# Kernel tuning notes

Measured on AMD Instinct MI355X. Metric: run time of the kernel, lower is better.

Reference implementation:

```python
import math, functools
import jax, jax.numpy as jnp
from jax import lax
import numpy as np


D_MODEL = 1024
BATCH = 8
SEQ = 4096
DEPTH = 2

GRID_W = 64
CTX_LEN = 256
EPS = 1e-6
ROPE_BASE = 10000.0
N_MOD = 6
F32 = jnp.float32
RET_HEADS = 4
RET_DK = 64
RET_DV = 128
RET_QK = RET_HEADS * RET_DK
RET_WIDTH = RET_HEADS * RET_DV
RET_CHUNK = 128
S5_WIDTH = D_MODEL - RET_WIDTH
S5_GROUP = 16
S5_GROUPS = S5_WIDTH // S5_GROUP
S5_STATE = 64
AB_CUTS = (RET_QK, 2 * RET_QK, 2 * RET_QK + RET_WIDTH, 2 * RET_QK + RET_WIDTH + S5_WIDTH)
AB_IN = 2 * RET_QK + 2 * RET_WIDTH + S5_WIDTH
HG_HEADS = 8
HG_DK = D_MODEL // HG_HEADS
HG_DV = D_MODEL // HG_HEADS
HG_CHUNK = 32
D_FF = 4 * D_MODEL
N_EVEN = (DEPTH + 1) // 2
N_ODD = DEPTH // 2


def _rmsnorm(x, g):
    xf = x.astype(F32)
    y = xf * lax.rsqrt(jnp.mean(jnp.square(xf), axis=-1, keepdims=True) + EPS)
    return (y * g.astype(F32)).astype(x.dtype)


def _head_rms(o):
    return o * lax.rsqrt(jnp.mean(jnp.square(o), axis=-1, keepdims=True) + EPS)


def _modulate(h, shift, scale):
    return h * (1.0 + scale) + shift


def _adaln(cond, w, b, n):
    return jnp.split(jax.nn.silu(cond) @ w + b, n, axis=-1)


def _sqrelu_mlp(h, w1, w2):
    return jnp.square(jax.nn.relu(h @ w1)) @ w2


def _flip(t, rev):
    return t[:, ::-1] if rev else t


def _split_heads(t, d):
    return t.astype(F32).reshape(t.shape[0], t.shape[1], -1, d)


def _grid_rope(n_tok):
    rows = n_tok // GRID_W
    row = jnp.broadcast_to(jnp.arange(rows, dtype=F32)[:, None], (rows, GRID_W)).reshape(-1)
    col = jnp.broadcast_to(jnp.arange(GRID_W, dtype=F32)[None, :], (rows, GRID_W)).reshape(-1)
    n_freq = RET_DK // 4
    inv = ROPE_BASE ** (-jnp.arange(n_freq, dtype=F32) / n_freq)
    ang = jnp.concatenate([row[:, None] * inv, col[:, None] * inv], axis=-1)
    return jnp.cos(ang), jnp.sin(ang)


def _rope(t, cos, sin):
    half = t.shape[-1] // 2
    t1, t2 = t[..., :half], t[..., half:]
    cs, sn = cos[None, :, None, :], sin[None, :, None, :]
    return jnp.concatenate([t1 * cs - t2 * sn, t1 * sn + t2 * cs], axis=-1)


def _retention_chunks(q, k, v, log_gamma, s0):
    b, n, h, _ = q.shape
    dv = v.shape[-1]
    c = min(RET_CHUNK, n)
    nc = n // c
    rs = lambda t: jnp.moveaxis(t.reshape(b, nc, c, h, t.shape[-1]), 1, 0)
    qc, kc, vc = rs(q), rs(k), rs(v)
    pos = jnp.arange(c, dtype=F32)
    diff = pos[:, None] - pos[None, :]
    decay = jnp.where(diff >= 0, jnp.exp(jnp.maximum(diff, 0.0)[None] * log_gamma[:, None, None]), 0.0)
    q_dec = jnp.exp((pos[:, None] + 1.0) * log_gamma[None])
    k_dec = jnp.exp((c - 1.0 - pos)[:, None] * log_gamma[None])
    c_dec = jnp.exp(c * log_gamma)
    att = jnp.einsum('nbihd,nbjhd->nbhij', qc, kc) * decay
    o_intra = jnp.einsum('nbhij,nbjhe->nbihe', att, vc)

    def step(s, inp):
        qn, kn, vn = inp
        o = jnp.einsum('bihd,ih,bhde->bihe', qn, q_dec, s)
        s = c_dec[None, :, None, None] * s + jnp.einsum('bjhd,jh,bjhe->bhde', kn, k_dec, vn)
        return s, o

    s_end, o_inter = lax.scan(step, s0, (qc, kc, vc))
    out = jnp.moveaxis(o_intra + o_inter, 0, 1).reshape(b, n, h, dv)
    return out, s_end


def _retention_state(k, v, log_gamma):
    n = k.shape[1]
    w = jnp.exp((n - 1.0 - jnp.arange(n, dtype=F32))[:, None] * log_gamma[None])
    return jnp.einsum('blhd,lh,blhe->bhde', k, w, v)


def _s5_discretise(a_re, a_im, log_dt, b_re, b_im):
    a_re, a_im = a_re.astype(F32), a_im.astype(F32)
    dt = jnp.exp(log_dt.astype(F32))[:, None]
    mag = jnp.exp(a_re * dt)
    ang = a_im * dt
    ab_re, ab_im = mag * jnp.cos(ang), mag * jnp.sin(ang)
    nr, ni = ab_re - 1.0, ab_im
    den = jnp.square(a_re) + jnp.square(a_im)
    fr = (nr * a_re + ni * a_im) / den
    fi = (ni * a_re - nr * a_im) / den
    b_re, b_im = b_re.astype(F32), b_im.astype(F32)
    bb_re = fr[..., None] * b_re - fi[..., None] * b_im
    bb_im = fr[..., None] * b_im + fi[..., None] * b_re
    return ab_re, ab_im, bb_re, bb_im


def _complex_affine_combine(e1, e2):
    a1r, a1i, b1r, b1i = e1
    a2r, a2i, b2r, b2i = e2
    return (a2r * a1r - a2i * a1i,
            a2r * a1i + a2i * a1r,
            a2r * b1r - a2i * b1i + b2r,
            a2r * b1i + a2i * b1r + b2i)


def _s5_scan(u, ab_re, ab_im, bb_re, bb_im, h0_re, h0_im):
    n = u.shape[1]
    x_re = jnp.einsum('blgm,gpm->blgp', u, bb_re)
    x_im = jnp.einsum('blgm,gpm->blgp', u, bb_im)
    x_re = x_re.at[:, 0].add(ab_re * h0_re - ab_im * h0_im)
    x_im = x_im.at[:, 0].add(ab_re * h0_im + ab_im * h0_re)
    shape = (1, n) + ab_re.shape
    a_re = jnp.broadcast_to(ab_re, shape)
    a_im = jnp.broadcast_to(ab_im, shape)
    _, _, h_re, h_im = lax.associative_scan(_complex_affine_combine, (a_re, a_im, x_re, x_im), axis=1)
    return h_re, h_im


def _s5_readout(h_re, h_im, c_re, c_im):
    return (jnp.einsum('blgp,gmp->blgm', h_re, c_re.astype(F32))
            - jnp.einsum('blgp,gmp->blgm', h_im, c_im.astype(F32)))


def _hgrn_gates(raw, lb):
    log_f = jnp.log(lb + (1.0 - lb) * jax.nn.sigmoid(raw))
    k = (1.0 - lb) * jax.nn.sigmoid(-raw)
    return log_f, k


def _hgrn_chunks(q, k, v, log_f, s0):
    b, n, h, _ = q.shape
    dv = v.shape[-1]
    c = min(HG_CHUNK, n)
    nc = n // c
    rs = lambda t: jnp.moveaxis(t.reshape(b, nc, c, h, t.shape[-1]), 1, 0)
    qc, kc, vc, lf = rs(q), rs(k), rs(v), rs(log_f)
    cum = jnp.cumsum(lf, axis=2)
    tot = cum[:, :, -1:]
    q_in = qc * jnp.exp(cum)
    k_in = kc * jnp.exp(-cum)
    k_out = kc * jnp.exp(tot - cum)
    mask = jnp.tril(jnp.ones((c, c), dtype=bool))
    att = jnp.where(mask, jnp.einsum('nbihd,nbjhd->nbhij', q_in, k_in), 0.0)
    o_intra = jnp.einsum('nbhij,nbjhe->nbihe', att, vc)

    def step(s, inp):
        qn, kn, vn, dn = inp
        o = jnp.einsum('bihd,bhde->bihe', qn, s)
        s = jnp.exp(dn)[:, 0, :, :, None] * s + jnp.einsum('bjhd,bjhe->bhde', kn, vn)
        return s, o

    s_end, o_inter = lax.scan(step, s0, (q_in, k_out, vc, tot))
    out = jnp.moveaxis(o_intra + o_inter, 0, 1).reshape(b, n, h, dv)
    return out, s_end


def _hgrn_state(k, v, log_f):
    cum = jnp.cumsum(log_f, axis=1)
    w = jnp.exp(cum[:, -1:] - cum)
    return jnp.einsum('blhd,blhe->bhde', k * w, v)


def _retention_s5_mixer(xl, xc, cos, sin, w_in, w_out, ret_logit, a_re, a_im, log_dt, b_re, b_im,
                        c_re, c_im, d_skip, w_glu, b_glu, ctx_out):
    b, n, _ = xl.shape
    bc, nc_tok, _ = xc.shape
    k_scale = RET_DK ** -0.5
    ql, kl, vl, ul, gl = jnp.split(xl @ w_in, AB_CUTS, axis=-1)
    if ctx_out:
        qc, kc, vc, uc, gc = jnp.split(xc @ w_in, AB_CUTS, axis=-1)
        qc = _split_heads(qc, RET_DK)
    else:
        kc, vc, uc = jnp.split(xc @ w_in[:, RET_QK:AB_CUTS[3]], [RET_QK, RET_QK + RET_WIDTH], axis=-1)
    ql = _rope(_split_heads(ql, RET_DK), cos, sin)
    kl = _rope(_split_heads(kl, RET_DK), cos, sin) * k_scale
    vl = _split_heads(vl, RET_DV)
    kc = _split_heads(kc, RET_DK) * k_scale
    vc = _split_heads(vc, RET_DV)
    ul_g = ul.astype(F32).reshape(b, n, S5_GROUPS, S5_GROUP)
    uc_g = uc.astype(F32).reshape(bc, nc_tok, S5_GROUPS, S5_GROUP)
    log_gamma = jax.nn.log_sigmoid(ret_logit.astype(F32))
    ret_zero = jnp.zeros((bc, RET_HEADS, RET_DK, RET_DV), F32)
    s5_zero = jnp.zeros((bc, S5_GROUPS, S5_STATE), F32)
    ret_l, ret_c, s5_l, s5_c = [], [], [], []
    for d in range(2):
        f = functools.partial(_flip, rev=(d == 1))
        lg = log_gamma[d]
        if ctx_out:
            o, s_ret = _retention_chunks(f(qc), f(kc), f(vc), lg, ret_zero)
            ret_c.append(f(o))
        else:
            s_ret = _retention_state(f(kc), f(vc), lg)
        o, _ = _retention_chunks(f(ql), f(kl), f(vl), lg, s_ret)
        ret_l.append(f(o))
        disc = _s5_discretise(a_re[d], a_im[d], log_dt[d], b_re[d], b_im[d])
        hc_re, hc_im = _s5_scan(f(uc_g), *disc, s5_zero, s5_zero)
        if ctx_out:
            s5_c.append(f(_s5_readout(hc_re, hc_im, c_re[d], c_im[d])))
        hl_re, hl_im = _s5_scan(f(ul_g), *disc, hc_re[:, -1], hc_im[:, -1])
        s5_l.append(f(_s5_readout(hl_re, hl_im, c_re[d], c_im[d])))

    def merge(ret, s5, g, u):
        bb, nn = u.shape[0], u.shape[1]
        r = _head_rms(ret[0] + ret[1]).reshape(bb, nn, RET_WIDTH) * jax.nn.silu(g.astype(F32))
        y = (s5[0] + s5[1]).reshape(bb, nn, S5_WIDTH) + d_skip.astype(F32) * u.astype(F32)
        y = jax.nn.gelu(y)
        y = y * jax.nn.sigmoid(y @ w_glu + b_glu)
        return jnp.concatenate([r, y], axis=-1) @ w_out

    yl = merge(ret_l, s5_l, gl, ul).astype(xl.dtype)
    yc = merge(ret_c, s5_c, gc, uc).astype(xc.dtype) if ctx_out else None
    return yl, yc


def _hgrn2_mixer(xl, xc, w_in, w_out, lower_bound, norm_g, ctx_out):
    D = D_MODEL
    bc = xc.shape[0]
    ql, ffl, fbl, il, gl = jnp.split(xl @ w_in, 5, axis=-1)
    if ctx_out:
        qc, ffc, fbc, ic, gc = jnp.split(xc @ w_in, 5, axis=-1)
        qc = _split_heads(qc, HG_DK)
    else:
        ffc, fbc, ic = jnp.split(xc @ w_in[:, D:4 * D], 3, axis=-1)
    ql = _split_heads(ql, HG_DK)
    il = _split_heads(il, HG_DV)
    ic = _split_heads(ic, HG_DV)
    raw_l, raw_c = (ffl, fbl), (ffc, fbc)
    zero = jnp.zeros((bc, HG_HEADS, HG_DK, HG_DV), F32)
    out_l, out_c = [], []
    for d in range(2):
        f = functools.partial(_flip, rev=(d == 1))
        lb = lower_bound[d].reshape(HG_HEADS, HG_DK)
# ... rest of the reference not shown
```

## Files before the change

### kernel.hip

```cpp
#include <hip/hip_runtime.h>
#include <cstdio>
#include <cstdint>

namespace pg8 {
#define PG8_LAS __attribute__((address_space(3)))
typedef unsigned short bf16_t;
typedef short bf16x8 __attribute__((ext_vector_type(8)));
typedef float f32x4 __attribute__((ext_vector_type(4)));
typedef unsigned u32x4 __attribute__((ext_vector_type(4)));
constexpr int BM = 256, BK = 64, HALF = 128, HTB = HALF * BK * 2, STAGE_BYTES = 8 * HTB, NXCD = 8, WGM = 8;

__host__ __device__ __forceinline__ int lds_byte(int r, int c) { const int st = (r >> 4) * 2 + (c >> 5), rr = r & 15, cc = c & 31, ob = rr * 64 + cc * 2; return st * 1024 + (ob ^ (((ob >> 9) & 1) << 5)); }
__host__ __device__ __forceinline__ void stage_rc(int b, int& R, int& C) { const int st = b / 1024, sb = b % 1024, swz = sb ^ (((sb >> 9) & 1) << 5); R = (st >> 1) * 16 + swz / 64; C = (st & 1) * 32 + (swz % 64) / 2; }
__host__ __device__ __forceinline__ int perm32(int rho) { const int n = rho >> 4, i = rho & 15; return 8 * (i >> 2) + 4 * n + (i & 3); }

struct Unit { int pm, pn; };
struct Gemm { const bf16_t* A; const bf16_t* Bt; int M, N, K, lda, ldb; };

struct StaticOrder {
    int nM, nN, nwg, G, c;
    __host__ __device__ void init(int M, int N, int G_, int c_) { nM = M / BM; nN = N / BM; nwg = nM * nN; G = G_; c = c_; }
    __host__ __device__ bool next(int i, Unit& u) const {
        const long L = (long)i * G + c; if (L >= nwg) return false;
        int wgid = (int)L; { const int q = nwg / NXCD, r = nwg % NXCD, xcd = wgid % NXCD, off = wgid / NXCD; wgid = (xcd < r ? xcd * (q + 1) : r * (q + 1) + (xcd - r) * q) + off; }
// ... 570 lines not shown
__device__ __forceinline__ void s5_scan(const float* HL, bf16* UA, const f32x2* AB, int gw, int NGW, int lane) {
    for (int w = gw; w < 512; w += NGW) {
        const int b = w >> 6, g = (w >> 1) & 31, d = w & 1;
        f32x2 a32 = AB[(d * 32 + g) * 64 + lane];
#pragma unroll
        for (int i = 0; i < 5; ++i) a32 = cmul(a32, a32);
        f32x2 h = (f32x2){0.f, 0.f};
        const size_t rbase = (size_t)g * S5RP + b * 136;
#pragma unroll 1
        for (int s0 = 0; s0 < 136; s0 += 34) {
            f32x2 hl[34];
#pragma unroll
            for (int k = 0; k < 34; ++k) { const int s = s0 + k, c = d == 0 ? s : (s < 8 ? 7 - s : 143 - s); hl[k] = *(const f32x2*)(HL + (rbase + c) * 256 + d * 128 + lane * 2); }
#pragma unroll
            for (int k = 0; k < 34; ++k) { const int s = s0 + k, c = d == 0 ? s : (s < 8 ? 7 - s : 143 - s);
                *(unsigned*)(UA + (rbase + c) * S5K + 512 + d * 128 + lane * 2) = pk2(h.x, h.y);
                h = cmul(a32, h) + hl[k]; }
        }
    }
}

typedef short bf16x8_t __attribute__((ext_vector_type(8)));
__device__ __forceinline__ bf16x8_t frag_rm(const LAS unsigned char* T, int RS, int r0, int k0, int lane) { return *(const LAS bf16x8_t*)(T + (r0 + (lane & 15)) * RS + (k0 + 8 * (lane >> 4)) * 2); }
#define MFMA16(a, b, c) __builtin_amdgcn_mfma_f32_16x16x32_bf16((a), (b), (c), 0, 0, 0)
typedef short v4i16_t __attribute__((ext_vector_type(4)));
__device__ __forceinline__ bf16x8_t frag_tr(const LAS unsigned char* T, int RS, int k0, int n0, int lane) {
    const int g = lane >> 4, q = (lane & 15) >> 2, p = lane & 3;
    const LAS unsigned char* a = T + (k0 + 8 * g + q) * RS + (n0 + 4 * p) * 2;
    const v4i16_t lo = __builtin_amdgcn_ds_read_tr16_b64_v4i16((LAS v4i16_t*)a);
    const v4i16_t hi = __builtin_amdgcn_ds_read_tr16_b64_v4i16((LAS v4i16_t*)(a + 4 * RS));
    return (bf16x8_t){lo[0], lo[1], lo[2], lo[3], hi[0], hi[1], hi[2], hi[3]};
}
__device__ __forceinline__ bf16x8_t scale_frag(bf16x8_t f, float sc) {
    const v4u w = __builtin_bit_cast(v4u, f); float t[8]; unpack8(w, t);
    v4u o; o.x = pk2(t[0] * sc, t[1] * sc); o.y = pk2(t[2] * sc, t[3] * sc); o.z = pk2(t[4] * sc, t[5] * sc); o.w = pk2(t[6] * sc, t[7] * sc);
    return __builtin_bit_cast(bf16x8_t, o);
}
constexpr int RCH = 34;
__device__ __forceinline__ int ret_row0(int b, int s) { return s < 2 ? ML + b * CTXL + s * 128 : b * SEQL + (s - 2) * 128; }
__device__ __forceinline__ void stage_v(LAS unsigned char* Vs, const bf16* P0, int row0, int h, int tid) {
#pragma unroll
    for (int k = 0; k < 4; ++k) { const int c = tid + 512 * k, j = c >> 4, ch = c & 15;
        *(LAS v4u*)(Vs + j * 272 + ch * 16) = *(const v4u*)(P0 + (size_t)(row0 + j) * P0LD + 512 + h * 128 + ch * 8); }
}
__device__ __forceinline__ void ret_passA_item(LAS unsigned char* lds, int it, const bf16* P0, const float* ret_logit, bf16* ULOC) {
    int tid_ = threadIdx.x; asm volatile("" : "+v"(tid_)); const int tid = tid_, lane = tid & 63, w = tid >> 6, g4 = lane >> 4;
    const int bh = it / RCH, s = it - bh * RCH, b = bh >> 2, h = bh & 3, row0 = ret_row0(b, s);
    const float lgf = log2f(1.0f / (1.0f + expf(-ret_logit[h]))), lgb = log2f(1.0f / (1.0f + expf(-ret_logit[4 + h])));
    LAS unsigned char* Kf = lds; LAS unsigned char* Kb = lds + 18432; LAS unsigned char* Vs = lds + 36864;
#pragma unroll
    for (int k = 0; k < 2; ++k) { const int c = tid + 512 * k, j = c >> 3, ch = c & 7;
        const v4u wv = *(const v4u*)(P0 + (size_t)(row0 + j) * P0LD + 256 + h * 64 + ch * 8); float t[8]; unpack8(wv, t);
        const float sf = exp2f((float)(127 - j) * lgf), sb = exp2f((float)j * lgb);
        v4u of, ob; of.x = pk2(t[0] * sf, t[1] * sf); of.y = pk2(t[2] * sf, t[3] * sf); of.z = pk2(t[4] * sf, t[5] * sf); of.w = pk2(t[6] * sf, t[7] * sf);
        ob.x = pk2(t[0] * sb, t[1] * sb); ob.y = pk2(t[2] * sb, t[3] * sb); ob.z = pk2(t[4] * sb, t[5] * sb); ob.w = pk2(t[6] * sb, t[7] * sb);
        *(LAS v4u*)(Kf + j * 144 + ch * 16) = of; *(LAS v4u*)(Kb + j * 144 + ch * 16) = ob; }
    stage_v(Vs, P0, row0, h, tid);
    __syncthreads();
    f32x4 acc[2][4];
#pragma unroll
    for (int d = 0; d < 2; ++d)
#pragma unroll
        for (int dt = 0; dt < 4; ++dt) acc[d][dt] = (f32x4){0.f, 0.f, 0.f, 0.f};
#pragma unroll
    for (int ks = 0; ks < 4; ++ks) { const bf16x8_t vb = frag_tr(Vs, 272, 32 * ks, 16 * w, lane);
#pragma unroll
        for (int dt = 0; dt < 4; ++dt) { acc[0][dt] = MFMA16(frag_tr(Kf, 144, 32 * ks, 16 * dt, lane), vb, acc[0][dt]); acc[1][dt] = MFMA16(frag_tr(Kb, 144, 32 * ks, 16 * dt, lane), vb, acc[1][dt]); } }
    const int e = 16 * w + (lane & 15);
#pragma unroll
    for (int d = 0; d < 2; ++d)
#pragma unroll
        for (int dt = 0; dt < 4; ++dt) { v2u o; o.x = pk2(acc[d][dt][0], acc[d][dt][1]); o.y = pk2(acc[d][dt][2], acc[d][dt][3]);
            *(v2u*)(ULOC + ((size_t)((bh * 2 + d) * RCH + s) * 128 + e) * 64 + 16 * dt + 4 * g4) = o; }
    __syncthreads();
}
__device__ __forceinline__ void ret_scan(const bf16* ULOC, bf16* SIN, const float* ret_logit, int gt, int NT) {
    for (int idx = gt; idx < 64 * 2048; idx += NT) {
        const int bhd = idx >> 11, off = (idx & 2047) * 4, dir = bhd & 1, h = (bhd >> 1) & 3;
        const float g128 = exp2f(128.0f * log2f(1.0f / (1.0f + expf(-ret_logit[dir * 4 + h]))));
        const size_t base = (size_t)bhd * RCH * 8192 + off;
        v2u u[RCH];
#pragma unroll
        for (int k = 0; k < RCH; ++k) { const int s = dir == 0 ? k : (k < 2 ? 1 - k : 35 - k); u[k] = *(const v2u*)(ULOC + base + (size_t)s * 8192); }
        float st[4] = {0.f, 0.f, 0.f, 0.f};
#pragma unroll
        for (int k = 0; k < RCH; ++k) { const int s = dir == 0 ? k : (k < 2 ? 1 - k : 35 - k);
            v2u o; o.x = pg8::cvt_pk_bf16(st[0], st[1]); o.y = pg8::cvt_pk_bf16(st[2], st[3]); *(v2u*)(SIN + base + (size_t)s * 8192) = o;
            st[0] = g128 * st[0] + bflo(u[k].x); st[1] = g128 * st[1] + bfhi(u[k].x); st[2] = g128 * st[2] + bflo(u[k].y); st[3] = g128 * st[3] + bfhi(u[k].y); }
    }
}
__device__ __forceinline__ void ret_passC_item(LAS unsigned char* lds, int it, const bf16* P0, const float* ret_logit, const bf16* SIN, bf16* RZ) {
    int tid_ = threadIdx.x; asm volatile("" : "+v"(tid_)); const int tid = tid_, lane = tid & 63, w = tid >> 6, g4 = lane >> 4, l15 = lane & 15;
    const int bh = it / RCH, s = it - bh * RCH, b = bh >> 2, h = bh & 3, row0 = ret_row0(b, s);
    const float lgf = log2f(1.0f / (1.0f + expf(-ret_logit[h]))), lgb = log2f(1.0f / (1.0f + expf(-ret_logit[4 + h])));
    LAS unsigned char* Qs = lds; LAS unsigned char* Ks = lds + 18432; LAS unsigned char* SfT = lds + 36864; LAS unsigned char* SbT = lds + 55296; LAS unsigned char* Vs = lds + 73728;
    LAS unsigned char* Pm = lds + 108544;
#pragma unroll
    for (int k = 0; k < 2; ++k) { const int c = tid + 512 * k, j = c >> 3, ch = c & 7;
        *(LAS v4u*)(Qs + j * 144 + ch * 16) = *(const v4u*)(P0 + (size_t)(row0 + j) * P0LD + h * 64 + ch * 8);
        *(LAS v4u*)(Ks + j * 144 + ch * 16) = *(const v4u*)(P0 + (size_t)(row0 + j) * P0LD + 256 + h * 64 + ch * 8);
        *(LAS v4u*)(SfT + j * 144 + ch * 16) = *(const v4u*)(SIN + ((size_t)((bh * 2 + 0) * RCH + s) * 128 + j) * 64 + ch * 8);
        *(LAS v4u*)(SbT + j * 144 + ch * 16) = *(const v4u*)(SIN + ((size_t)((bh * 2 + 1) * RCH + s) * 128 + j) * 64 + ch * 8); }
    stage_v(Vs, P0, row0, h, tid);
    const int il = 16 * w + l15;
    const size_t row = (size_t)(row0 + il);
    v2u gatew[8];
#pragma unroll
    for (int t = 0; t < 8; ++t) gatew[t] = *(const v2u*)(P0 + row * P0LD + 1024 + h * 128 + 16 * t + 4 * g4);
    __syncthreads();
    f32x4 accO[8], accA[8];
#pragma unroll
    for (int t = 0; t < 8; ++t) { accO[t] = (f32x4){0.f, 0.f, 0.f, 0.f}; accA[t] = (f32x4){0.f, 0.f, 0.f, 0.f}; }
    { const float af = exp2f((float)(il + 1) * lgf), ab = exp2f((float)(128 - il) * lgb);
#pragma unroll
      for (int ks = 0; ks < 2; ++ks) { const bf16x8_t q = frag_rm(Qs, 144, 16 * w, 32 * ks, lane); const bf16x8_t qf = scale_frag(q, af), qb = scale_frag(q, ab);
#pragma unroll
          for (int t = 0; t < 8; ++t) { accA[t] = MFMA16(frag_rm(Ks, 144, 16 * t, 32 * ks, lane), q, accA[t]);
              accO[t] = MFMA16(frag_rm(SfT, 144, 16 * t, 32 * ks, lane), qf, accO[t]); accO[t] = MFMA16(frag_rm(SbT, 144, 16 * t, 32 * ks, lane), qb, accO[t]); } } }
#pragma unroll
    for (int t = 0; t < 8; ++t) { float pv[4];
#pragma unroll
        for (int r = 0; r < 4; ++r) { const int j = 16 * t + 4 * g4 + r;
            const float dm = il > j ? exp2f((float)(il - j) * lgf) : (il < j ? exp2f((float)(j - il) * lgb) : 2.0f); pv[r] = accA[t][r] * dm; }
        v2u pw; pw.x = pk2(pv[0], pv[1]); pw.y = pk2(pv[2], pv[3]); *(LAS v2u*)(Pm + il * 272 + (16 * t + 4 * g4) * 2) = pw; }
    __syncthreads();
#pragma unroll
    for (int ks = 0; ks < 4; ++ks) { const bf16x8_t p = frag_rm(Pm, 272, 16 * w, 32 * ks, lane);
#pragma unroll
        for (int t = 0; t < 8; ++t) accO[t] = MFMA16(frag_tr(Vs, 272, 32 * ks, 16 * t, lane), p, accO[t]); }
    float ss = 0.f;
#pragma unroll
    for (int t = 0; t < 8; ++t) ss += (accO[t][0] * accO[t][0] + accO[t][1] * accO[t][1]) + (accO[t][2] * accO[t][2] + accO[t][3] * accO[t][3]);
    ss += __shfl_xor(ss, 16); ss += __shfl_xor(ss, 32);
    const float rs = 1.0f / sqrtf(ss * (1.f / 128.f) + EPSN);
#pragma unroll
    for (int t = 0; t < 8; ++t) { const float g0 = bflo(gatew[t].x), g1 = bfhi(gatew[t].x), g2 = bflo(gatew[t].y), g3 = bfhi(gatew[t].y);
        v2u o; o.x = pk2(accO[t][0] * rs * siluf_(g0), accO[t][1] * rs * siluf_(g1)); o.y = pk2(accO[t][2] * rs * siluf_(g2), accO[t][3] * rs * siluf_(g3));
        *(v2u*)(RZ + row * 1024 + h * 128 + 16 * t + 4 * g4) = o; }
    __syncthreads();
}
__device__ __forceinline__ int hg_row0(int b, int dir, int st) {
    if (st < 8) { const int c = dir ? 7 - st : st; return ML + b * CTXL + c * 32; }
    const int c = dir ? 135 - st : st - 8; return b * SEQL + c * 32;
}
struct HgRaw { v4u q0, q1, l0, l1, v; };
#define HG_ISSUE(R_, st_) do { const int r0_ = hg_row0(b, dir, (st_)); \
        const bf16* qp_ = P1 + (size_t)(r0_ + rtok) * 5120 + h * 128 + rseg; \
        (R_).q0 = *(const v4u*)qp_; (R_).q1 = *(const v4u*)(qp_ + (size_t)16 * 5120); (R_).l0 = *(const v4u*)(qp_ + 1024 + dir * 1024); (R_).l1 = *(const v4u*)(qp_ + (size_t)16 * 5120 + 1024 + dir * 1024); \
        (R_).v = *(const v4u*)(P1 + (size_t)(r0_ + tv) * 5120 + 3072 + h * 128 + eh * 64 + eseg); } while (0)
__device__ __forceinline__ float f16bits(unsigned short hbits) { return (float)__builtin_bit_cast(_Float16, hbits); }
__device__ __forceinline__ void hgrn_item(LAS unsigned char* lds, int it, const bf16* P1, bf16* OS, unsigned char* ws) {
    int tid_ = threadIdx.x; asm volatile("" : "+v"(tid_)); const int tid = tid_;
    const int lane = tid & 63, w = tid >> 6, g4 = lane >> 4, l15 = lane & 15;
    const bool active = w < 4;
    const int dir = it & 1, et = w & 3, td = tid & 255, d = td & 127, tq = td >> 7, tv = td >> 3, eseg = (td & 7) * 8;
    const int rtok = td >> 4, rseg = (td & 15) * 8;
    const int b = it >> 5, h = (it >> 2) & 7, eh = (it >> 1) & 1;
    LAS unsigned char* base = lds;
    LAS unsigned char* QI = base; LAS unsigned char* KI = base + 8704; LAS unsigned char* LR = base + 17408; LAS unsigned char* KT = base + 26112; LAS unsigned char* VT = base + 36352; LAS unsigned char* PM = base + 41472;
    LAS float* DEC = (LAS float*)(base + 44032);
    f32x4 S[8];
#pragma unroll
    for (int t = 0; t < 8; ++t) S[t] = (f32x4){0.f, 0.f, 0.f, 0.f};
    HgRaw R[4];
    v2u pend[2] = {(v2u){0u, 0u}, (v2u){0u, 0u}};
    if (active) { HG_ISSUE(R[0], 0); HG_ISSUE(R[1], 1); HG_ISSUE(R[2], 2); }
#pragma unroll 1
    for (int st4 = 0; st4 < 136; st4 += 4) {
#pragma unroll
    for (int u = 0; u < 4; ++u) {
        const int st = st4 + u;
        const int row0 = hg_row0(b, dir, st);
        __syncthreads();
        if (active) {
        *(LAS v4u*)(QI + rtok * 272 + rseg * 2) = R[u].q0; *(LAS v4u*)(QI + (rtok + 16) * 272 + rseg * 2) = R[u].q1;
        *(LAS v4u*)(LR + rtok * 272 + rseg * 2) = R[u].l0; *(LAS v4u*)(LR + (rtok + 16) * 272 + rseg * 2) = R[u].l1;
        const v4u vr = R[u].v;
        { LAS unsigned short* vp = (LAS unsigned short*)(VT + eseg * 80 + tv * 2);
          vp[0 * 40] = (unsigned short)(vr.x & 0xffffu); vp[1 * 40] = (unsigned short)(vr.x >> 16); vp[2 * 40] = (unsigned short)(vr.y & 0xffffu); vp[3 * 40] = (unsigned short)(vr.y >> 16);
          vp[4 * 40] = (unsigned short)(vr.z & 0xffffu); vp[5 * 40] = (unsigned short)(vr.z >> 16); vp[6 * 40] = (unsigned short)(vr.w & 0xffffu); vp[7 * 40] = (unsigned short)(vr.w >> 16); }
        if (st >= 9) { const int prow = hg_row0(b, dir, st - 1);
            bf16* obase = dir == 0 ? OS + (size_t)prow * 1024 : (bf16*)(ws + ws_ob(b)) + (size_t)(prow - b * SEQL) * 1024;
#pragma unroll
            for (int t2 = 0; t2 < 2; ++t2) *(v2u*)(obase + (size_t)(16 * t2 + l15) * 1024 + h * 128 + eh * 64 + 16 * et + 4 * g4) = pend[t2]; }
        if (st + 3 < 136) HG_ISSUE(R[(u + 3) & 3], st + 3);
        }
        __syncthreads();
        if (active) {
            const int dpl = lane & 15, tq8 = lane >> 4, d0 = 2 * ((w & 3) * 16 + dpl), t0 = tq8 * 8;
            float la[8], lb[8], Ta = 0.f, Tb = 0.f;
#pragma unroll
            for (int i = 0; i < 8; ++i) { const unsigned wv = *(const LAS unsigned*)(LR + (t0 + i) * 272 + d0 * 2); la[i] = f16lo(wv); lb[i] = f16hi(wv); Ta += la[i]; Tb += lb[i]; }
            const float A0 = __shfl(Ta, dpl), A1 = __shfl(Ta, 16 + dpl), A2 = __shfl(Ta, 32 + dpl), A3 = __shfl(Ta, 48 + dpl);
            const float B0 = __shfl(Tb, dpl), B1 = __shfl(Tb, 16 + dpl), B2 = __shfl(Tb, 32 + dpl), B3 = __shfl(Tb, 48 + dpl);
            const float tota = (A0 + A1) + (A2 + A3), totb = (B0 + B1) + (B2 + B3);
            float basea, baseb;
            if (dir == 0) { basea = (tq8 > 0 ? A0 : 0.f) + (tq8 > 1 ? A1 : 0.f) + (tq8 > 2 ? A2 : 0.f); baseb = (tq8 > 0 ? B0 : 0.f) + (tq8 > 1 ? B1 : 0.f) + (tq8 > 2 ? B2 : 0.f); }
            else          { basea = (tq8 < 3 ? A3 : 0.f) + (tq8 < 2 ? A2 : 0.f) + (tq8 < 1 ? A1 : 0.f); baseb = (tq8 < 3 ? B3 : 0.f) + (tq8 < 2 ? B2 : 0.f) + (tq8 < 1 ? B1 : 0.f); }
            float ea = __expf(basea), eb = __expf(baseb); const float eta = __expf(tota), etb = __expf(totb);
            float koa[8], kob[8];
#pragma unroll
            for (int ii = 0; ii < 8; ++ii) { const int i = dir == 0 ? ii : 7 - ii;
                const float fa = __expf(la[i]), fb = __expf(lb[i]); ea *= fa; eb *= fb;
                LAS unsigned* qp = (LAS unsigned*)(QI + (t0 + i) * 272 + d0 * 2); const unsigned qw = *qp;
                const float kia = (1.0f - fa) * __builtin_amdgcn_rcpf(ea), kib = (1.0f - fb) * __builtin_amdgcn_rcpf(eb);
                *qp = pk2(bflo(qw) * ea, bfhi(qw) * eb);
                *(LAS unsigned*)(KI + (t0 + i) * 272 + d0 * 2) = pk2(kia, kib);
                koa[i] = kia * eta; kob[i] = kib * etb; }
            v4u k0, k1;
            k0.x = pk2(koa[0], koa[1]); k0.y = pk2(koa[2], koa[3]); k0.z = pk2(koa[4], koa[5]); k0.w = pk2(koa[6], koa[7]);
            k1.x = pk2(kob[0], kob[1]); k1.y = pk2(kob[2], kob[3]); k1.z = pk2(kob[4], kob[5]); k1.w = pk2(kob[6], kob[7]);
            *(LAS v4u*)(KT + d0 * 80 + t0 * 2) = k0; *(LAS v4u*)(KT + (d0 + 1) * 80 + t0 * 2) = k1;
            if (tq8 == 0) { DEC[d0] = eta; DEC[d0 + 1] = etb; }
        }
        __syncthreads();
        if (active) {
            const int it1 = et >> 1, jt1 = et & 1;
            f32x4 ap = (f32x4){0.f, 0.f, 0.f, 0.f};
#pragma unroll
            for (int ks = 0; ks < 4; ++ks) ap = MFMA16(frag_rm(QI, 272, 16 * it1, 32 * ks, lane), frag_rm(KI, 272, 16 * jt1, 32 * ks, lane), ap);
#pragma unroll
            for (int r = 0; r < 4; ++r) { const int i = 16 * it1 + 4 * g4 + r, j = 16 * jt1 + l15; const bool keep = dir == 0 ? (j <= i) : (j >= i);
                *(LAS unsigned short*)(PM + i * 80 + j * 2) = keep ? (unsigned short)f2bf(ap[r]) : (unsigned short)0; }
        }
        __syncthreads();
        if (active) {
            bf16x8_t sb[4];
#pragma unroll
            for (int ks = 0; ks < 4; ++ks) { v4u t; t.x = pk2(S[2 * ks][0], S[2 * ks][1]); t.y = pk2(S[2 * ks][2], S[2 * ks][3]); t.z = pk2(S[2 * ks + 1][0], S[2 * ks + 1][1]); t.w = pk2(S[2 * ks + 1][2], S[2 * ks + 1][3]);
                sb[ks] = __builtin_bit_cast(bf16x8_t, t); }
            const bf16x8_t vfrag = frag_rm(VT, 80, 16 * et, 0, lane);
            f32x4 o[2];
#pragma unroll
            for (int t2 = 0; t2 < 2; ++t2) {
                o[t2] = MFMA16(vfrag, frag_rm(PM, 80, 16 * t2, 0, lane), ((f32x4){0.f, 0.f, 0.f, 0.f}));
#pragma unroll
                for (int ks = 0; ks < 4; ++ks) { const LAS unsigned char* qrow = QI + (16 * t2 + l15) * 272 + (32 * ks + 4 * g4) * 2;
                    const v2u qa = *(const LAS v2u*)qrow, qb = *(const LAS v2u*)(qrow + 32);
                    v4u qq; qq.x = qa.x; qq.y = qa.y; qq.z = qb.x; qq.w = qb.y;
                    o[t2] = MFMA16(sb[ks], __builtin_bit_cast(bf16x8_t, qq), o[t2]); }
            }
#pragma unroll
            for (int dt = 0; dt < 8; ++dt) { const f32x4 dv = *(const LAS f32x4*)(DEC + 16 * dt + 4 * g4);
                S[dt] = MFMA16(frag_rm(KT, 80, 16 * dt, 0, lane), vfrag, S[dt] * dv); }
#pragma unroll
            for (int t2 = 0; t2 < 2; ++t2) { pend[t2].x = pk2(o[t2][0], o[t2][1]); pend[t2].y = pk2(o[t2][2], o[t2][3]); }
        }
    }
    }
    if (active) { const int prow = hg_row0(b, dir, 135);
      bf16* obase = dir == 0 ? OS + (size_t)prow * 1024 : (bf16*)(ws + ws_ob(b)) + (size_t)(prow - b * SEQL) * 1024;
#pragma unroll
      for (int t2 = 0; t2 < 2; ++t2) *(v2u*)(obase + (size_t)(16 * t2 + l15) * 1024 + h * 128 + eh * 64 + 16 * et + 4 * g4) = pend[t2]; }
    __syncthreads();
}

struct Args { const float* in[28]; float* out; unsigned char* ws; };
enum { I_X = 0, I_C, I_CTX, I_CCTX, I_WMOD, I_BMOD, I_NMIX, I_NMLP, I_W1, I_W2, I_ABWIN, I_ABWOUT, I_RETL, I_S5ARE, I_S5AIM, I_S5DT, I_S5BRE, I_S5BIM, I_S5CRE, I_S5CIM, I_S5D, I_S5WGLU, I_S5BGLU, I_HGWIN, I_HGWOUT, I_HGLB, I_HGNORM, I_NFIN };

__global__ void __launch_bounds__(NWAVES * 64, 2) mk_fwd(Args args) {
    extern __shared__ __attribute__((aligned(16))) unsigned char lds_raw[];
    LAS unsigned char* lds = (LAS unsigned char*)lds_raw;
    volatile LAS unsigned* MISC = (volatile LAS unsigned*)(lds + MISC_OFF);
    const int tid = threadIdx.x, lane = tid & 63, wave = __builtin_amdgcn_readfirstlane(tid >> 6);
    const int G = gridDim.x;
    const int vcu = (G % 8 == 0) ? ((int)blockIdx.x % 8) * (G / 8) + (int)blockIdx.x / 8 : (int)blockIdx.x;
    const int gw = vcu * NWAVES + wave, NGW = G * NWAVES;
    unsigned char* ws = args.ws;
    gu32* ctl = (gu32*)(ws + WS_CTL);
    for (int u = tid; u < (LDS_BYTES - LDSCTL_OFF) / 4; u += NWAVES * 64) ((LAS unsigned*)(lds + LDSCTL_OFF))[u] = 0u;
    __syncthreads();
    XcdBarrier bar = xcd_barrier_post((unsigned*)(ctl + CW_BAR), MISC + 8);
#define GRID_BAR() xcd_barrier(bar)

    float* MOD = (float*)(ws + WS_MOD); float* CS = (float*)(ws + WS_CS);
    f32x2* AB = (f32x2*)(ws + WS_S5T); float* LB = (float*)(ws + WS_LB);
    float* HC = (float*)(ws + WS_HC);
    bf16* Win0 = (bf16*)(ws + WS_WIN0); bf16* Wout0 = (bf16*)(ws + WS_WOUT0); bf16* Wglu = (bf16*)(ws + WS_WGLU);
    bf16* W1t0 = (bf16*)(ws + WS_W1_0); bf16* W2t0 = (bf16*)(ws + WS_W2_0); bf16* W1t1 = (bf16*)(ws + WS_W1_1); bf16* W2t1 = (bf16*)(ws + WS_W2_1); bf16* Whg = (bf16*)(ws + WS_WHG); bf16* Whgo = (bf16*)(ws + WS_WHGO);
    bf16* XN = (bf16*)(ws + WS_XN); bf16* P0b = (bf16*)(ws + WS_P0); bf16* P1b = (bf16*)(ws + WS_P1); bf16* Hb = (bf16*)(ws + WS_H);
    bf16* ULOC = (bf16*)(ws + WS_ULOC); bf16* SIN = (bf16*)(ws + WS_SIN);
    bf16* UA = (bf16*)(ws + WS_UA); bf16* Bc = (bf16*)(ws + WS_BC); bf16* Ws5 = (bf16*)(ws + WS_WS5); float* HLOC = (float*)(ws + WS_HLOC);
    bf16* RZ = (bf16*)(ws + WS_RZ); bf16* Yb = (bf16*)(ws + WS_Y); bf16* OS = (bf16*)(ws + WS_XN);
    float* OUT = args.out;

    {
        LAS float* scr = (LAS float*)(lds + RING_OFF + wave * 16384);
        constexpr int I_A = 16 * 64, I_B = 16 * 32, I_G = 8 * 16, I_1 = 16 * 128, I_2 = 64 * 32, I_H = 16 * 160, I_O = 16 * 32;
        constexpr int NITEMS = I_A + I_B + I_G + 2 * I_1 + 2 * I_2 + I_H + I_O;
        for (int it = gw; it < NITEMS; it += NGW) {
            int r = it;
            if (r < I_A) { p0_transpose_item<true>(args.in[I_ABWIN], 1024, 2048, Win0, scr, r, lane); continue; } r -= I_A;
            if (r < I_B) { p0_transpose_item<false>(args.in[I_ABWOUT], 1024, 1024, Wout0, scr, r, lane); continue; } r -= I_B;
            if (r < I_G) { p0_transpose_item<false>(args.in[I_S5WGLU], 512, 512, Wglu, scr, r, lane); continue; } r -= I_G;
            if (r < 2 * I_1) { const int l = r / I_1; p0_transpose_item<false>(args.in[I_W1] + (size_t)l * 1024 * 4096, 1024, 4096, l ? W1t1 : W1t0, scr, r % I_1, lane); continue; } r -= 2 * I_1;
            if (r < 2 * I_2) { const int l = r / I_2; p0_transpose_item<false>(args.in[I_W2] + (size_t)l * 1024 * 4096, 4096, 1024, l ? W2t1 : W2t0, scr, r % I_2, lane); continue; } r -= 2 * I_2;
            if (r < I_H) { p0_transpose_item<false>(args.in[I_HGWIN], 1024, 5120, Whg, scr, r, lane); continue; } r -= I_H;
            p0_transpose_item<false>(args.in[I_HGWOUT], 1024, 1024, Whgo, scr, r, lane);
        }
        __syncthreads();
        if ((int)blockIdx.x < 96) {
            LAS float* Ssil = (LAS float*)lds; LAS float* red = (LAS float*)(lds + 36864);
            for (int i = tid; i < 9 * 1024; i += NWAVES * 64) { const int r = i >> 10, k = i & 1023; const float v = r < 8 ? args.in[I_C][r * 1024 + k] : args.in[I_CCTX][k]; Ssil[i] = v / (1.0f + expf(-v)); }
            __syncthreads();
            for (int it = blockIdx.x; it < 96; it += G) {
                const int l = it / 48, col0 = (it % 48) * 128, cgp = tid & 31, ksl = tid >> 5;
                const float* W = args.in[I_WMOD] + (size_t)l * 1024 * NMOD + col0 + 4 * cgp;
                f32x4 a[9];
#pragma unroll
                for (int r = 0; r < 9; ++r) a[r] = (f32x4){0.f, 0.f, 0.f, 0.f};
                for (int kk = 0; kk < 64; ++kk) { const int k = ksl * 64 + kk; const f32x4 w = *(const f32x4*)(W + (size_t)k * NMOD);
#pragma unroll
                    for (int r = 0; r < 9; ++r) a[r] += w * Ssil[r * 1024 + k]; }
#pragma unroll
                for (int r = 0; r < 9; ++r) *(LAS f32x4*)(red + (ksl * 9 + r) * 128 + 4 * cgp) = a[r];
                __syncthreads();
                for (int o = tid; o < 9 * 128; o += NWAVES * 64) { const int r = o >> 7, cc = o & 127; float s = args.in[I_BMOD][l * NMOD + col0 + cc];
                    for (int q = 0; q < 16; ++q) s += red[(q * 9 + r) * 128 + cc];
                    MOD[(size_t)(l * 9 + r) * NMOD + col0 + cc] = s; }
                __syncthreads();
            }
        }
        { const int first = G >= 128 ? 96 : 0, nb_ = G >= 128 ? 32 : G;
          if ((int)blockIdx.x >= first && (int)blockIdx.x < first + nb_) { __syncthreads();
            for (int g5 = (int)blockIdx.x - first; g5 < 32; g5 += nb_)
                s5_tables_item(lds, g5, args.in[I_S5ARE], args.in[I_S5AIM], args.in[I_S5DT], args.in[I_S5BRE], args.in[I_S5BIM], args.in[I_S5CRE], args.in[I_S5CIM], Bc, Ws5); } }
        const int gt = gw * 64 + lane, NT = NGW * 64;
        for (int i = gt; i < SEQL * 32; i += NT) { const int t = i >> 5, dd = i & 31; const float inv = powf(10000.0f, -(float)(dd & 15) / 16.0f);
            const float a = (dd < 16 ? (float)(t >> 6) : (float)(t & 63)) * inv; CS[2 * i] = cosf(a); CS[2 * i + 1] = sinf(a); }
        for (int i = gt; i < 2 * 32 * 64; i += NT) {
            const float dt = expf(args.in[I_S5DT][i >> 6]); const float are = args.in[I_S5ARE][i], aim = args.in[I_S5AIM][i];
            const float mag = expf(are * dt), ang = aim * dt; const float abr = mag * cosf(ang), abi = mag * sinf(ang);
            const float nr = abr - 1.0f, ni = abi, den = are * are + aim * aim; const float fr = (nr * are + ni * aim) / den, fi = (ni * are - nr * aim) / den;
            AB[i] = (f32x2){abr, abi}; (void)fr; (void)fi;
        }
        for (int i = gt; i < 2 * 1024; i += NT) { const int d = i >> 10, j = i & 1023; const float x0 = args.in[I_HGLB][(d * 2 + 0) * 1024 + j], x1 = args.in[I_HGLB][(d * 2 + 1) * 1024 + j];
            const float mx = fmaxf(x0, x1), e0 = expf(x0 - mx), e1 = expf(x1 - mx); const float g0 = e0 / (e0 + e1), g1 = e1 / (e0 + e1); LB[i] = (g0 + g1) - g0; }
    }
    GRID_BAR();
    norm_mod_rows(args.in[I_X], args.in[I_CTX], MT, args.in[I_NMIX], MOD, 0, DM, XN, gw, NGW, lane);
    GRID_BAR();
    { pg8::Gemm g{XN, Win0, MT, 2048, 1024, 1024, 1024}; pg8::StaticOrder S; S.init(MT, 2048, G, (int)blockIdx.x); EpiProj0 E{P0b, CS, UA};
      pg8::gemm_phase<EpiProj0, pg8::StaticOrder, true, true>(lds + RING_OFF, g, S, E); }
    GRID_BAR();
    { pg8::Gemm g{UA, Ws5, 32 * S5RP, 32 * 256, 512, S5K, 512}; pg8::BatchOrder S; S.init(32, 5, 1, G, (int)blockIdx.x); EpiHloc E{HLOC};
      pg8::gemm_phase<EpiHloc, pg8::BatchOrder, true, true>(lds + RING_OFF, g, S, E);
      __syncthreads();
      for (int it = (int)blockIdx.x; it < 32 * RCH; it += G) ret_passA_item(lds, it, P0b, args.in[I_RETL], ULOC); }
    GRID_BAR();
    s5_scan(HLOC, UA, AB, gw, NGW, lane);
    ret_scan(ULOC, SIN, args.in[I_RETL], gw * 64 + lane, NGW * 64);
    GRID_BAR();
    { pg8::Gemm g{UA, Bc, 32 * S5RP, 32 * 512, S5K, S5K, S5K}; pg8::BatchOrder S; S.init(32, 5, 2, G, (int)blockIdx.x); EpiS5Out E{UA, args.in[I_S5D], Yb};
      pg8::gemm_phase<EpiS5Out, pg8::BatchOrder, true, true>(lds + RING_OFF, g, S, E);
      __syncthreads();
      for (int it = (int)blockIdx.x; it < 32 * RCH; it += G) ret_passC_item(lds, it, P0b, args.in[I_RETL], SIN, RZ); }
    GRID_BAR();
    { pg8::Gemm g{Yb, Wglu, MT, 512, 512, 512, 512}; pg8::StaticOrder S; S.init(MT, 512, G, (int)blockIdx.x); EpiGlu E{Yb, args.in[I_S5BGLU], RZ + 512};
      pg8::gemm_phase<EpiGlu, pg8::StaticOrder, true, true>(lds + RING_OFF, g, S, E); }
    GRID_BAR();
    { pg8::Gemm g{RZ, Wout0, MT, 1024, 1024, 1024, 1024}; pg8::StaticOrder S; S.init(MT, 1024, G, (int)blockIdx.x); EpiResid E{args.in[I_X], args.in[I_CTX], OUT, HC, MOD + 2 * DM};
      pg8::gemm_phase<EpiResid, pg8::StaticOrder, true, true>(lds + RING_OFF, g, S, E); }
    GRID_BAR();
    norm_mod_rows(OUT, HC, MT, args.in[I_NMLP], MOD, 3 * DM, 4 * DM, XN, gw, NGW, lane);
    GRID_BAR();
    { pg8::Gemm g{XN, W1t0, MT, DFF, 1024, 1024, 1024}; pg8::StaticOrder S; S.init(MT, DFF, G, (int)blockIdx.x); EpiSqrelu E{Hb};
      pg8::gemm_phase<EpiSqrelu, pg8::StaticOrder, true, true>(lds + RING_OFF, g, S, E); }
    GRID_BAR();
    { pg8::Gemm g{Hb, W2t0, MT, 1024, DFF, DFF, DFF}; pg8::StaticOrder S; S.init(MT, 1024, G, (int)blockIdx.x); EpiResid E{OUT, HC, OUT, HC, MOD + 5 * DM};
      pg8::gemm_phase<EpiResid, pg8::StaticOrder, true, true>(lds + RING_OFF, g, S, E); }
    GRID_BAR();
    const float* MOD1 = MOD + (size_t)9 * NMOD;
    norm_mod_rows(OUT, HC, MT, args.in[I_NMIX] + DM, MOD1, 0, DM, XN, gw, NGW, lane);
    GRID_BAR();
    { pg8::Gemm g{XN, Whg, MT, 5120, 1024, 1024, 1024}; pg8::StaticOrder S; S.init(MT, 5120, G, (int)blockIdx.x); EpiProj1 E{P1b, LB};
      pg8::gemm_phase<EpiProj1, pg8::StaticOrder, true, true>(lds + RING_OFF, g, S, E); }
    GRID_BAR();
    for (int i = blockIdx.x; i < 256; i += G) hgrn_item(lds, i, P1b, OS, ws);
    GRID_BAR();
    merge1_rows(OS, ws, P1b, args.in[I_HGNORM], gw, NGW, lane);
    GRID_BAR();
    { pg8::Gemm g{OS, Whgo, ML, 1024, 1024, 1024, 1024}; pg8::StaticOrder S; S.init(ML, 1024, G, (int)blockIdx.x); EpiResid E{OUT, HC, OUT, HC, MOD1 + 2 * DM};
      pg8::gemm_phase<EpiResid, pg8::StaticOrder, true, true>(lds + RING_OFF, g, S, E); }
    GRID_BAR();
    norm_mod_rows(OUT, HC, ML, args.in[I_NMLP] + DM, MOD1, 3 * DM, 4 * DM, XN, gw, NGW, lane);
    GRID_BAR();
    { pg8::Gemm g{XN, W1t1, ML, DFF, 1024, 1024, 1024}; pg8::StaticOrder S; S.init(ML, DFF, G, (int)blockIdx.x); EpiSqrelu E{Hb};
      pg8::gemm_phase<EpiSqrelu, pg8::StaticOrder, true, true>(lds + RING_OFF, g, S, E); }
    GRID_BAR();
    { pg8::Gemm g{Hb, W2t1, ML, 1024, DFF, DFF, DFF}; pg8::StaticOrder S; S.init(ML, 1024, G, (int)blockIdx.x); EpiResid E{OUT, HC, OUT, HC, MOD1 + 5 * DM};
      pg8::gemm_phase<EpiResid, pg8::StaticOrder, true, true>(lds + RING_OFF, g, S, E); }
    GRID_BAR();
    final_norm_rows(OUT, args.in[I_NFIN], gw, NGW, lane);
}

extern "C" void kernel_launch(void* const* d_in, const int* in_sizes, int n_in, void* d_out, int out_size, void* d_ws, size_t ws_size, hipStream_t stream) {
    static int grid = 0;
    if (grid == 0) {
        if (n_in != 28 || in_sizes[0] != ML * DM || out_size != ML * DM || ws_size < WS_END) { fprintf(stderr, "kernel_launch: unexpected shapes (n_in %d, in0 %d, out %d, ws %zu)\n", n_in, n_in > 0 ? in_sizes[0] : -1, out_size, ws_size); grid = -1; return; }
        int dev = 0, cus = 0, per_cu = 0;
        if (hipGetDevice(&dev) != hipSuccess || hipDeviceGetAttribute(&cus, hipDeviceAttributeMultiprocessorCount, dev) != hipSuccess) { grid = -1; return; }
        if (hipFuncSetAttribute((const void*)mk_fwd, hipFuncAttributeMaxDynamicSharedMemorySize, LDS_BYTES) != hipSuccess) { fprintf(stderr, "kernel_launch: hipFuncSetAttribute failed\n"); grid = -1; return; }
        if (hipOccupancyMaxActiveBlocksPerMultiprocessor(&per_cu, (const void*)mk_fwd, NWAVES * 64, LDS_BYTES) != hipSuccess || per_cu < 1) { fprintf(stderr, "kernel_launch: occupancy query says %d blocks per CU\n", per_cu); }
        (void)hipGetLastError();
        grid = cus;
    }
    if (grid < 0) return;
// ... 7 lines not shown
```

Baseline: 2.922 ms.

## Warp-specialize HGRN chunk loop into producer/consumer waves with double-buffered LDS

```diff
diff --git a/kernel.hip b/kernel.hip
--- a/kernel.hip
+++ b/kernel.hip
@@ -746,41 +746,57 @@
 __device__ __forceinline__ void hgrn_item(LAS unsigned char* lds, int it, const bf16* P1, bf16* OS, unsigned char* ws) {
     int tid_ = threadIdx.x; asm volatile("" : "+v"(tid_)); const int tid = tid_;
     const int lane = tid & 63, w = tid >> 6, g4 = lane >> 4, l15 = lane & 15;
-    const bool active = w < 4;
-    const int dir = it & 1, et = w & 3, td = tid & 255, d = td & 127, tq = td >> 7, tv = td >> 3, eseg = (td & 7) * 8;
+    const bool fe = w >= 4;
+    const int dir = it & 1, et = w & 3, td = tid & 255, tv = td >> 3, eseg = (td & 7) * 8;
     const int rtok = td >> 4, rseg = (td & 15) * 8;
     const int b = it >> 5, h = (it >> 2) & 7, eh = (it >> 1) & 1;
-    LAS unsigned char* base = lds;
-    LAS unsigned char* QI = base; LAS unsigned char* KI = base + 8704; LAS unsigned char* LR = base + 17408; LAS unsigned char* KT = base + 26112; LAS unsigned char* VT = base + 36352; LAS unsigned char* PM = base + 41472;
-    LAS float* DEC = (LAS float*)(base + 44032);
+    LAS unsigned char* LR = lds + 71680;
+#define HG_QI(p) (lds + (p) * 35840)
+#define HG_KT(p) (lds + (p) * 35840 + 8704)
+#define HG_VT(p) (lds + (p) * 35840 + 18944)
+#define HG_PM(p) (lds + (p) * 35840 + 24064)
+#define HG_KI(p) (lds + (p) * 35840 + 27136)
+#define HG_DEC(p) ((LAS float*)(lds + (p) * 35840 + 26624))
     f32x4 S[8];
 #pragma unroll
     for (int t = 0; t < 8; ++t) S[t] = (f32x4){0.f, 0.f, 0.f, 0.f};
     HgRaw R[4];
     v2u pend[2] = {(v2u){0u, 0u}, (v2u){0u, 0u}};
-    if (active) { HG_ISSUE(R[0], 0); HG_ISSUE(R[1], 1); HG_ISSUE(R[2], 2); }
+    if (fe) { HG_ISSUE(R[0], 0); HG_ISSUE(R[1], 1); HG_ISSUE(R[2], 2); }
 #pragma unroll 1
-    for (int st4 = 0; st4 < 136; st4 += 4) {
+    for (int s4 = 0; s4 < 140; s4 += 4) {
 #pragma unroll
     for (int u = 0; u < 4; ++u) {
-        const int st = st4 + u;
-        const int row0 = hg_row0(b, dir, st);
-        __syncthreads();
-        if (active) {
-        *(LAS v4u*)(QI + rtok * 272 + rseg * 2) = R[u].q0; *(LAS v4u*)(QI + (rtok + 16) * 272 + rseg * 2) = R[u].q1;
-        *(LAS v4u*)(LR + rtok * 272 + rseg * 2) = R[u].l0; *(LAS v4u*)(LR + (rtok + 16) * 272 + rseg * 2) = R[u].l1;
-        const v4u vr = R[u].v;
-        { LAS unsigned short* vp = (LAS unsigned short*)(VT + eseg * 80 + tv * 2);
-          vp[0 * 40] = (unsigned short)(vr.x & 0xffffu); vp[1 * 40] = (unsigned short)(vr.x >> 16); vp[2 * 40] = (unsigned short)(vr.y & 0xffffu); vp[3 * 40] = (unsigned short)(vr.y >> 16);
-          vp[4 * 40] = (unsigned short)(vr.z & 0xffffu); vp[5 * 40] = (unsigned short)(vr.z >> 16); vp[6 * 40] = (unsigned short)(vr.w & 0xffffu); vp[7 * 40] = (unsigned short)(vr.w >> 16); }
-        if (st >= 9) { const int prow = hg_row0(b, dir, st - 1);
-            bf16* obase = dir == 0 ? OS + (size_t)prow * 1024 : (bf16*)(ws + ws_ob(b)) + (size_t)(prow - b * SEQL) * 1024;
-#pragma unroll
-            for (int t2 = 0; t2 < 2; ++t2) *(v2u*)(obase + (size_t)(16 * t2 + l15) * 1024 + h * 128 + eh * 64 + 16 * et + 4 * g4) = pend[t2]; }
-        if (st + 3 < 136) HG_ISSUE(R[(u + 3) & 3], st + 3);
+        const int sl = s4 + u;
+        const int pf = sl & 1, pb = pf ^ 1;
+        const bool fe_on = fe && sl < 136, be_on = !fe && sl >= 1 && sl <= 136;
+        if (fe_on) {
+            LAS unsigned char* QI = HG_QI(pf); LAS unsigned char* VT = HG_VT(pf);
+            *(LAS v4u*)(QI + rtok * 272 + rseg * 2) = R[u].q0; *(LAS v4u*)(QI + (rtok + 16) * 272 + rseg * 2) = R[u].q1;
+            *(LAS v4u*)(LR + rtok * 272 + rseg * 2) = R[u].l0; *(LAS v4u*)(LR + (rtok + 16) * 272 + rseg * 2) = R[u].l1;
+            const v4u vr = R[u].v;
+            LAS unsigned short* vp = (LAS unsigned short*)(VT + eseg * 80 + tv * 2);
+            vp[0 * 40] = (unsigned short)(vr.x & 0xffffu); vp[1 * 40] = (unsigned short)(vr.x >> 16); vp[2 * 40] = (unsigned short)(vr.y & 0xffffu); vp[3 * 40] = (unsigned short)(vr.y >> 16);
+            vp[4 * 40] = (unsigned short)(vr.z & 0xffffu); vp[5 * 40] = (unsigned short)(vr.z >> 16); vp[6 * 40] = (unsigned short)(vr.w & 0xffffu); vp[7 * 40] = (unsigned short)(vr.w >> 16);
+            if (sl + 3 < 136) HG_ISSUE(R[(u + 3) & 3], sl + 3);
+        }
+        if (be_on) {
+            if (sl >= 10) { const int prow = hg_row0(b, dir, sl - 2);
+                bf16* obase = dir == 0 ? OS + (size_t)prow * 1024 : (bf16*)(ws + ws_ob(b)) + (size_t)(prow - b * SEQL) * 1024;
+#pragma unroll
+                for (int t2 = 0; t2 < 2; ++t2) *(v2u*)(obase + (size_t)(16 * t2 + l15) * 1024 + h * 128 + eh * 64 + 16 * et + 4 * g4) = pend[t2]; }
+            LAS unsigned char* QI = HG_QI(pb); LAS unsigned char* KI = HG_KI(pb); LAS unsigned char* PM = HG_PM(pb);
+            const int it1 = et >> 1, jt1 = et & 1;
+            f32x4 ap = (f32x4){0.f, 0.f, 0.f, 0.f};
+#pragma unroll
+            for (int ks = 0; ks < 4; ++ks) ap = MFMA16(frag_rm(QI, 272, 16 * it1, 32 * ks, lane), frag_rm(KI, 272, 16 * jt1, 32 * ks, lane), ap);
+#pragma unroll
+            for (int r = 0; r < 4; ++r) { const int i = 16 * it1 + 4 * g4 + r, j = 16 * jt1 + l15; const bool keep = dir == 0 ? (j <= i) : (j >= i);
+                *(LAS unsigned short*)(PM + i * 80 + j * 2) = keep ? (unsigned short)f2bf(ap[r]) : (unsigned short)0; }
         }
         __syncthreads();
-        if (active) {
+        if (fe_on) {
+            LAS unsigned char* QI = HG_QI(pf); LAS unsigned char* KT = HG_KT(pf); LAS float* DEC = HG_DEC(pf); LAS unsigned char* KI = HG_KI(pf);
             const int dpl = lane & 15, tq8 = lane >> 4, d0 = 2 * ((w & 3) * 16 + dpl), t0 = tq8 * 8;
             float la[8], lb[8], Ta = 0.f, Tb = 0.f;
 #pragma unroll
@@ -807,18 +823,9 @@
             *(LAS v4u*)(KT + d0 * 80 + t0 * 2) = k0; *(LAS v4u*)(KT + (d0 + 1) * 80 + t0 * 2) = k1;
             if (tq8 == 0) { DEC[d0] = eta; DEC[d0 + 1] = etb; }
         }
-        __syncthreads();
-        if (active) {
-            const int it1 = et >> 1, jt1 = et & 1;
-            f32x4 ap = (f32x4){0.f, 0.f, 0.f, 0.f};
-#pragma unroll
-            for (int ks = 0; ks < 4; ++ks) ap = MFMA16(frag_rm(QI, 272, 16 * it1, 32 * ks, lane), frag_rm(KI, 272, 16 * jt1, 32 * ks, lane), ap);
-#pragma unroll
-            for (int r = 0; r < 4; ++r) { const int i = 16 * it1 + 4 * g4 + r, j = 16 * jt1 + l15; const bool keep = dir == 0 ? (j <= i) : (j >= i);
-                *(LAS unsigned short*)(PM + i * 80 + j * 2) = keep ? (unsigned short)f2bf(ap[r]) : (unsigned short)0; }
-        }
-        __syncthreads();
-        if (active) {
+        if (be_on) {
+            LAS unsigned char* QI = HG_QI(pb); LAS unsigned char* VT = HG_VT(pb); LAS unsigned char* PM = HG_PM(pb);
+            LAS unsigned char* KT = HG_KT(pb); LAS float* DEC = HG_DEC(pb);
             bf16x8_t sb[4];
 #pragma unroll
             for (int ks = 0; ks < 4; ++ks) { v4u t; t.x = pk2(S[2 * ks][0], S[2 * ks][1]); t.y = pk2(S[2 * ks][2], S[2 * ks][3]); t.z = pk2(S[2 * ks + 1][0], S[2 * ks + 1][1]); t.w = pk2(S[2 * ks + 1][2], S[2 * ks + 1][3]);
@@ -840,13 +847,20 @@
 #pragma unroll
             for (int t2 = 0; t2 < 2; ++t2) { pend[t2].x = pk2(o[t2][0], o[t2][1]); pend[t2].y = pk2(o[t2][2], o[t2][3]); }
         }
-    }
-    }
-    if (active) { const int prow = hg_row0(b, dir, 135);
+        __syncthreads();
+    }
+    }
+    if (!fe) { const int prow = hg_row0(b, dir, 135);
       bf16* obase = dir == 0 ? OS + (size_t)prow * 1024 : (bf16*)(ws + ws_ob(b)) + (size_t)(prow - b * SEQL) * 1024;
 #pragma unroll
       for (int t2 = 0; t2 < 2; ++t2) *(v2u*)(obase + (size_t)(16 * t2 + l15) * 1024 + h * 128 + eh * 64 + 16 * et + 4 * g4) = pend[t2]; }
     __syncthreads();
+#undef HG_QI
+#undef HG_KT
+#undef HG_VT
+#undef HG_PM
+#undef HG_DEC
+#undef HG_KI
 }
 
 struct Args { const float* in[28]; float* out; unsigned char* ws; };
```

New measurement: 2.852 ms. 1.02x faster.
